# Kernel optimization log

Hardware: AMD Instinct MI355X
Metric: run time of the kernel (lower is better)

Reference implementation:

```python
import math
import jax
import jax.numpy as jnp
from jax import lax

D_MODEL = 1024
BATCH = 16
SEQ = 2048
DEPTH = 2

GRID_W = 64
CTX_LEN = 256
EXPAND = 2
D_INNER = EXPAND * D_MODEL
A_HEADS = 8
A_HEAD_DIM = 64
A_V_DIM = 2 * A_HEAD_DIM
A_WIDTH = A_HEADS * A_V_DIM
POOL_WIDTH = D_INNER - A_WIDTH
POOL_WINDOWS = (2, 4, 8, 16)
POOL_GROUP = POOL_WIDTH // len(POOL_WINDOWS)
A_SPLITS = (A_WIDTH, 2 * A_WIDTH, 3 * A_WIDTH, 3 * A_WIDTH + POOL_WIDTH)
A_IN_COLS = 3 * A_WIDTH + POOL_WIDTH + D_INNER
Q_BLOCK = 128
ROPE_THETA = 10000.0
H_ORDER = 2
H_WIDTH = D_INNER
H_IN_COLS = (H_ORDER + 1) * H_WIDTH + D_INNER
SHORT_CONV = 3
FILTER_EMB = 33
FILTER_BANDS = (FILTER_EMB - 1) // 2
FILTER_HIDDEN = 64
DECAY_TARGET = 1e-2
FAST_DECAY_PCT = 0.3
SLOW_DECAY_PCT = 1.5
RMS_EPS = 1e-6
SUBLN_EPS = 1e-5
N_EVEN = (DEPTH + 1) // 2
N_ODD = DEPTH // 2


def rmsnorm(x, g, eps=RMS_EPS):
    xf = x.astype(jnp.float32)
    y = xf * lax.rsqrt(jnp.mean(xf * xf, axis=-1, keepdims=True) + eps)
    return (y * g.astype(jnp.float32)).astype(x.dtype)


def _ada(cond, w, b):
    return jnp.split(jax.nn.silu(cond) @ w + b, 3, axis=-1)


def _modulate(x, g, shift, scale):
    return rmsnorm(x, g) * (1 + scale) + shift


def _ctx_read_later(i):
    return any(j % 2 == 0 for j in range(i + 1, DEPTH))


def axial_rope_tables(rows, dtype):
    row = jnp.repeat(jnp.arange(rows), GRID_W).astype(jnp.float32)
    col = jnp.tile(jnp.arange(GRID_W), rows).astype(jnp.float32)
    half = A_HEAD_DIM // 2
    inv = ROPE_THETA ** (-jnp.arange(0, half, 2, dtype=jnp.float32) / half)
    ar, ac = row[:, None] * inv, col[:, None] * inv
    ang = jnp.concatenate([ar, ar, ac, ac], axis=-1)
    return jnp.cos(ang).astype(dtype), jnp.sin(ang).astype(dtype)


def apply_rope(t, cos, sin):
    r1, r2, c1, c2 = jnp.split(t, 4, axis=-1)
    rot = jnp.concatenate([-r2, r1, -c2, c1], axis=-1)
    return t * cos[:, None, :] + rot * sin[:, None, :]


def _split_heads_qk(t, cos=None, sin=None):
    b, n = t.shape[:2]
    t = t.reshape(b, n, 2 * A_HEADS, A_HEAD_DIM)
    if cos is not None:
        t = apply_rope(t, cos, sin)
    return t.reshape(b, n, A_HEADS, 2, A_HEAD_DIM)


def diff_attention(q, k, v, lam):
    s = jnp.einsum('bqhid,bkhid->bhiqk', q, k).astype(jnp.float32) * (A_HEAD_DIM ** -0.5)
    p = jax.nn.softmax(s, axis=-1)
    a = p[:, :, 0] - lam * p[:, :, 1]
    return jnp.einsum('bhqk,bkhe->bqhe', a.astype(v.dtype), v)


def blocked_diff_attention(q, k, v, lam):
    b, n = q.shape[:2]
    nb = n // Q_BLOCK
    qb = q.reshape(b, nb, Q_BLOCK, *q.shape[2:]).swapaxes(0, 1)
    ob = lax.map(lambda qi: diff_attention(qi, k, v, lam), qb)
    return ob.swapaxes(0, 1).reshape(b, n, *ob.shape[3:])


def multiscale_pool(p, pool_w, pool_scale):
    n = p.shape[1]
    pf = p.astype(jnp.float32)
    cs = jnp.concatenate([jnp.zeros_like(pf[:, :1]), jnp.cumsum(pf, axis=1)], axis=1)
    t = jnp.arange(n)
    outs = []
    for gi, win in enumerate(POOL_WINDOWS):
        lo = jnp.clip(t - win // 2, 0, n)
        hi = jnp.clip(t + win - win // 2, 0, n)
        sl = slice(gi * POOL_GROUP, (gi + 1) * POOL_GROUP)
        csg = cs[..., sl]
        mean = (csg[:, hi] - csg[:, lo]) / (hi - lo).astype(jnp.float32)[:, None]
        outs.append(mean - pf[..., sl])
    m = jnp.stack(outs, axis=2).astype(p.dtype)
    y = jnp.einsum('blgc,gcd->blgd', m, pool_w).reshape(p.shape)
    return y * pool_scale


def _diffpool_out(o, p, g, subln_g, pool_w, pool_scale, w_out, lam_init):
    o = rmsnorm(o, subln_g, SUBLN_EPS) * (1.0 - lam_init)
    o = o.reshape(*o.shape[:2], A_WIDTH)
    y = jnp.concatenate([o, multiscale_pool(p, pool_w, pool_scale)], axis=-1)
    return (y * jax.nn.silu(g)) @ w_out


def diffpool_layer(h_lat, h_ctx, cos, sin, w_in, lq1, lk1, lq2, lk2, subln_g, pool_w, pool_scale,
                   w_out, lam_init, update_ctx):
    f32 = jnp.float32
    lam = (jnp.exp(jnp.sum(lq1.astype(f32) * lk1.astype(f32)))
           - jnp.exp(jnp.sum(lq2.astype(f32) * lk2.astype(f32))) + lam_init)
    q, k, v, p, g = jnp.split(h_lat @ w_in, A_SPLITS, axis=-1)
    q = _split_heads_qk(q, cos, sin)
    k = _split_heads_qk(k, cos, sin)
    v = v.reshape(*v.shape[:2], A_HEADS, A_V_DIM)
    if update_ctx:
        q_c, k_c, v_c, p_c, g_c = jnp.split(h_ctx @ w_in, A_SPLITS, axis=-1)
    else:
        k_c, v_c = jnp.split(h_ctx @ w_in[:, A_WIDTH:3 * A_WIDTH], 2, axis=-1)
    k_c = _split_heads_qk(k_c)
    v_c = v_c.reshape(*v_c.shape[:2], A_HEADS, A_V_DIM)
    k_all = jnp.concatenate([k_c, k], axis=1)
    v_all = jnp.concatenate([v_c, v], axis=1)
    o = blocked_diff_attention(q, k_all, v_all, lam)
    y_lat = _diffpool_out(o, p, g, subln_g, pool_w, pool_scale, w_out, lam_init)
    y_ctx = None
    if update_ctx:
        o_c = diff_attention(_split_heads_qk(q_c), k_c, v_c, lam)
        y_ctx = _diffpool_out(o_c, p_c, g_c, subln_g, pool_w, pool_scale, w_out, lam_init)
    return y_lat, y_ctx


def short_conv(u, w, b):
    n = u.shape[1]
    pad = SHORT_CONV // 2
    up = jnp.pad(u, ((0, 0), (pad, SHORT_CONV - 1 - pad), (0, 0)))
    y = b
    for j in range(SHORT_CONV):
        y = y + up[:, j:j + n] * w[j]
    return y


def hyena_filters(n, w0, b0, f0, w1, b1, f1, w2, b2, f2, wout):
    f32 = jnp.float32
    t = jnp.linspace(0.0, 1.0, n, dtype=f32)[:, None]
    w = 2.0 * math.pi * jnp.arange(n, dtype=f32)[:, None] / n
    bands = jnp.linspace(1e-4, FILTER_BANDS - 1, FILTER_BANDS, dtype=f32)[None, :]
    z = jnp.concatenate([t, jnp.cos(bands * w), -jnp.sin(bands * w)], axis=-1)
    h = jnp.sin(f0.astype(f32) * (z @ w0.astype(f32) + b0.astype(f32)))
    h = jnp.sin(f1.astype(f32) * (h @ w1.astype(f32) + b1.astype(f32)))
    h = jnp.sin(f2.astype(f32) * (h @ w2.astype(f32) + b2.astype(f32)))
    h = (h @ wout.astype(f32)).reshape(n, H_ORDER, 2, H_WIDTH)
    max_decay = math.log(DECAY_TARGET) / FAST_DECAY_PCT
    min_decay = math.log(DECAY_TARGET) / SLOW_DECAY_PCT
    deltas = jnp.linspace(min_decay, max_decay, H_WIDTH, dtype=f32)
    decay = jnp.exp(-t * jnp.abs(deltas))
    h = h * decay[:, None, None, :]
    fwd, bwd = h[:, :, 0], h[:, :, 1]
    g = jnp.concatenate([fwd, jnp.zeros_like(fwd[:1]), bwd[1:][::-1]], axis=0)
    return jnp.fft.rfft(g, axis=0)


def long_conv(u, gf, bias):
    n = u.shape[1]
    uf32 = u.astype(jnp.float32)
    uf = jnp.fft.rfft(uf32, n=2 * n, axis=1)
    y = jnp.fft.irfft(uf * gf[None], n=2 * n, axis=1)[:, :n]
    return (y + uf32 * bias.astype(jnp.float32)).astype(u.dtype)


def hyena_mixer(h, w_in, conv_w, conv_b, w0, b0, f0, w1, b1, f1, w2, b2, f2, wout, fbias, w_out):
    proj = h @ w_in
    u = short_conv(proj[..., :(H_ORDER + 1) * H_WIDTH], conv_w, conv_b)
    gate = proj[..., (H_ORDER + 1) * H_WIDTH:]
    v, x1, x2 = jnp.split(u, H_ORDER + 1, axis=-1)
    gf = hyena_filters(h.shape[1], w0, b0, f0, w1, b1, f1, w2, b2, f2, wout)
    z = x1 * long_conv(v, gf[:, 0], fbias[0])
    z = x2 * long_conv(z, gf[:, 1], fbias[1])
    return (z * jax.nn.silu(gate)) @ w_out


def setup_inputs(seed: int = 0) -> dict:
    key = jax.random.key(seed)
    ks = iter(jax.random.split(key, 40))
    nrm = lambda shape, s: jax.random.normal(next(ks), shape, jnp.float32) * s
    D, E, FH = D_MODEL, D_INNER, FILTER_HIDDEN
    return {
        'x': nrm((BATCH, SEQ, D), 1.0),
        'c': nrm((BATCH, D), 1.0),
        'ctx': nrm((BATCH, CTX_LEN, D), 1.0),
        'c_ctx': nrm((D,), 1.0),
        'norm_g': 1.0 + nrm((DEPTH, D), 0.02),
        'ada_w': nrm((DEPTH, D, 3 * D), 0.2 * D ** -0.5),
        'ada_b': nrm((DEPTH, 3 * D), 0.02),
        'final_g': 1.0 + nrm((D,), 0.02),
        'a_w_in': nrm((N_EVEN, D, A_IN_COLS), D ** -0.5),
        'a_lam_q1': nrm((N_EVEN, A_HEAD_DIM), 0.1),
        'a_lam_k1': nrm((N_EVEN, A_HEAD_DIM), 0.1),
        'a_lam_q2': nrm((N_EVEN, A_HEAD_DIM), 0.1),
        'a_lam_k2': nrm((N_EVEN, A_HEAD_DIM), 0.1),
        'a_subln_g': 1.0 + nrm((N_EVEN, A_V_DIM), 0.02),
        'a_pool_w': nrm((N_EVEN, len(POOL_WINDOWS), POOL_GROUP, POOL_GROUP), POOL_GROUP ** -0.5),
        'a_pool_scale': 0.5 + nrm((N_EVEN, POOL_WIDTH), 0.05),
        'a_w_out': nrm((N_EVEN, E, D), E ** -0.5),
        'h_w_in': nrm((N_ODD, D, H_IN_COLS), D ** -0.5),
        'h_conv_w': nrm((N_ODD, SHORT_CONV, (H_ORDER + 1) * H_WIDTH), SHORT_CONV ** -0.5),
        'h_conv_b': nrm((N_ODD, (H_ORDER + 1) * H_WIDTH), 0.02),
        'h_filt_w0': nrm((N_ODD, FILTER_EMB, FH), FILTER_EMB ** -0.5),
        'h_filt_b0': nrm((N_ODD, FH), 0.1),
        'h_filt_f0': 1.0 + nrm((N_ODD, FH), 0.1),
        'h_filt_w1': nrm((N_ODD, FH, FH), FH ** -0.5),
        'h_filt_b1': nrm((N_ODD, FH), 0.1),
        'h_filt_f1': 1.0 + nrm((N_ODD, FH), 0.1),
        'h_filt_w2': nrm((N_ODD, FH, FH), FH ** -0.5),
        'h_filt_b2': nrm((N_ODD, FH), 0.1),
        'h_filt_f2': 1.0 + nrm((N_ODD, FH), 0.1),
        'h_filt_wout': nrm((N_ODD, FH, 2 * H_ORDER * H_WIDTH), 0.02),
        'h_filt_bias': nrm((N_ODD, H_ORDER, H_WIDTH), 0.5),
        'h_w_out': nrm((N_ODD, E, D), E ** -0.5),
    }


def reference(x, c, ctx, c_ctx, norm_g, ada_w, ada_b, final_g, a_w_in, a_lam_q1, a_lam_k1, a_lam_q2,
              a_lam_k2, a_subln_g, a_pool_w, a_pool_scale, a_w_out, h_w_in, h_conv_w, h_conv_b,
# ... rest of the reference not shown
```

## Files before the change

kernel.hip:

```cpp
#include <hip/hip_runtime.h>
#include <hip/hip_cooperative_groups.h>
#include <cstdio>
#include <cstdint>
namespace cg = cooperative_groups;

#define DI __device__ __forceinline__
#define LAS __attribute__((address_space(3)))
typedef unsigned short u16;
typedef short bf16x8 __attribute__((ext_vector_type(8)));
typedef float f32x4 __attribute__((ext_vector_type(4)));
typedef float f32x2 __attribute__((ext_vector_type(2)));
typedef float f32x16 __attribute__((ext_vector_type(16)));
typedef unsigned u32x4 __attribute__((ext_vector_type(4)));
typedef unsigned u32x2 __attribute__((ext_vector_type(2)));
typedef __bf16 bf16x2_t __attribute__((ext_vector_type(2)));

DI unsigned pk2(float lo, float hi) { bf16x2_t v = __builtin_convertvector((f32x2){lo, hi}, bf16x2_t); return __builtin_bit_cast(unsigned, v); }
DI float bflo(unsigned w) { return __uint_as_float(w << 16); }
DI float bfhi(unsigned w) { return __uint_as_float(w & 0xffff0000u); }
DI float bf1(u16 h) { return __uint_as_float(((unsigned)h) << 16); }
DI float silu_f(float v) { return v * __builtin_amdgcn_rcpf(1.f + __builtin_amdgcn_exp2f(-1.4426950408889634f * v)); }
template <int M> DI float swz_xor(float v) { return __int_as_float(__builtin_amdgcn_ds_swizzle(__float_as_int(v), 0x1f | (M << 10))); }
DI float wave_sum(float v) {
  v += swz_xor<1>(v); v += swz_xor<2>(v); v += swz_xor<4>(v); v += swz_xor<8>(v); v += swz_xor<16>(v);
  return __uint_as_float(__builtin_amdgcn_readlane(__float_as_uint(v), 0)) + __uint_as_float(__builtin_amdgcn_readlane(__float_as_uint(v), 32));
}
DI float bperm(int idx4, float v) { return __int_as_float(__builtin_amdgcn_ds_bpermute(idx4, __float_as_int(v))); }

DI int lane_id() { int l; asm volatile("v_mbcnt_lo_u32_b32 %0, -1, 0\n\tv_mbcnt_hi_u32_b32 %0, -1, %0" : "=v"(l)); return l; }
#define OTID(wv) ((wv) * 64 + lane_id())
DI void gsync(unsigned* bar, unsigned target, int wv) {
  __syncthreads();
  if (wv == 0 && lane_id() == 0) {
    __hip_atomic_fetch_add(bar, 1u, __ATOMIC_RELEASE, __HIP_MEMORY_SCOPE_AGENT);
    while (__hip_atomic_load(bar, __ATOMIC_RELAXED, __HIP_MEMORY_SCOPE_AGENT) < target) __builtin_amdgcn_s_sleep(2);
    __builtin_amdgcn_fence(__ATOMIC_ACQUIRE, "agent");
  }
  __syncthreads();
}
constexpr int NB = 16, SEQ = 2048, DM = 1024, NTOK = NB * SEQ, CTXL = 256, NCTX = NB * CTXL, KALL = SEQ + CTXL;
constexpr size_t MB = 1024 * 1024;
constexpr size_t WS_ROPE = 4096;
constexpr size_t WS_GATE = 16384;
constexpr size_t WS_KPART = 147456;
constexpr size_t WS_ADAP = 256 * 1024;
constexpr size_t WS_H3 = 4 * MB;
constexpr size_t WS_WA = 5 * MB;
constexpr size_t WS_WAO = 17 * MB;
constexpr size_t WS_PW = 21 * MB;
constexpr size_t WS_WH = 22 * MB;
constexpr size_t WS_WHO = 38 * MB;
constexpr size_t WS_F = 42 * MB;
constexpr size_t WS_H = 74 * MB;
constexpr size_t WS_L = 138 * MB;
constexpr size_t WS_HC = WS_L;
constexpr size_t WS_K = WS_L + 8 * MB;
constexpr size_t WS_VT = WS_K + 72 * MB;
constexpr size_t WS_G = WS_VT + 72 * MB;
constexpr size_t WS_UT = WS_L;
constexpr size_t WS_ZT = WS_L + 128 * MB;
constexpr size_t WS_Z = WS_H;
constexpr size_t WS_END = 418 * MB;

struct Params { const float* in[32]; float* out; unsigned char* ws; };
enum { I_X = 0, I_C, I_CTX, I_CCTX, I_NORMG, I_ADAW, I_ADAB, I_FINALG, I_AWIN, I_LQ1, I_LK1, I_LQ2, I_LK2, I_SUBLN, I_POOLW, I_POOLS, I_AWOUT,
       I_HWIN, I_CONVW, I_CONVB, I_FW0, I_FB0, I_FF0, I_FW1, I_FB1, I_FF1, I_FW2, I_FB2, I_FF2, I_FWOUT, I_FBIAS, I_HWOUT };

namespace pg8 {
constexpr int BM = 256, BK = 64, HALF = 128, HTB = HALF * BK * 2, STAGE_BYTES = 8 * HTB, NXCD = 8, WGM = 8;
DI int lds_byte(int r, int c) { const int st = (r >> 4) * 2 + (c >> 5), rr = r & 15, cc = c & 31, ob = rr * 64 + cc * 2; return st * 1024 + (ob ^ (((ob >> 9) & 1) << 5)); }
DI void stage_rc(int b, int& R, int& C) { const int st = b / 1024, sb = b % 1024, swz = sb ^ (((sb >> 9) & 1) << 5); R = (st >> 1) * 16 + swz / 64; C = (st & 1) * 32 + (swz % 64) / 2; }
DI int perm32(int rho) { const int n = rho >> 4, i = rho & 15; return 8 * (i >> 2) + 4 * n + (i & 3); }
struct Unit { int pm, pn; };
struct Gemm { const u16* A; const u16* Bt; int M, N, K, lda, ldb; };
struct StaticOrder {
  int nM, nN, nwg, G, c;
  DI void init(int M, int N, int G_, int c_) { nM = M / BM; nN = N / BM; nwg = nM * nN; G = G_; c = c_; }
  DI bool next(int i, Unit& u) const {
    const long L = (long)i * G + c; if (L >= nwg) return false;
    int wgid = (int)L; { const int q = nwg / NXCD, r = nwg % NXCD, xcd = wgid % NXCD, off = wgid / NXCD; wgid = (xcd < r ? xcd * (q + 1) : r * (q + 1) + (xcd - r) * q) + off; }
    const int nig = WGM * nN, gid = wgid / nig, fm = gid * WGM, gsz = (nM - fm) < WGM ? (nM - fm) : WGM;
    u.pm = fm + ((wgid % nig) % gsz); u.pn = (wgid % nig) / gsz; return true;
  }
};
template <class Epi>
DI void gemm_phase(LAS unsigned char* lds, const Gemm g, const StaticOrder& S, const Epi& E, int wv) {
  const int wid = wv, lane = lane_id(), tid = wid * 64 + lane, wr = wid >> 2, wc = wid & 3, fr = lane & 15, fq = lane >> 4;
  const int K = g.K, nt = K / BK;
  unsigned voffA[2], voffB[2];
#pragma unroll
  for (int i = 0; i < 2; ++i) { int R, C; stage_rc(tid * 16 + i * 8192, R, C); const int Rb = Epi::PERM ? ((R & ~31) + perm32(R & 31)) : R;
    voffA[i] = (unsigned)(R * g.lda + C) * 2u; voffB[i] = (unsigned)(Rb * g.ldb + C) * 2u; }
  const size_t kstep = (size_t)(BK * 2);
  const size_t hstepA = (size_t)HALF * g.lda * 2, hstepB = (size_t)HALF * g.ldb * 2;
  const size_t tstepA = 2 * hstepA, tstepB = 2 * hstepB;
  const unsigned ldsw = (unsigned)wid * 1024u;
  const int aoff = lds_byte(wr * 64 + fr, fq * 8), boff = lds_byte(wc * 32 + fr, fq * 8);
#define PG8_SA(b, h) (((b) * 2 + (h)) * HTB)
#define PG8_SB(b, h) ((4 + (b) * 2 + (h)) * HTB)
#define PG8_STAGE(bufoff, gbase, voff) do { _Pragma("unroll") for (int _i = 0; _i < 2; ++_i) \
    __builtin_amdgcn_global_load_lds((const unsigned*)((const char*)(gbase) + (voff)[_i]), (LAS unsigned*)(lds + (bufoff) + ldsw + _i * 8192), 16, 0, 0); } while (0)
#define PG8_LDA(dst, b, h) do { _Pragma("unroll") for (int m = 0; m < 4; ++m) _Pragma("unroll") for (int k = 0; k < 2; ++k) dst[m][k] = *(const LAS bf16x8*)(lds + PG8_SA(b, h) + aoff + m * 2048 + k * 1024); } while (0)
#define PG8_LDB(dst, b, h) do { _Pragma("unroll") for (int n = 0; n < 2; ++n) _Pragma("unroll") for (int k = 0; k < 2; ++k) dst[n][k] = *(const LAS bf16x8*)(lds + PG8_SB(b, h) + boff + n * 2048 + k * 1024); } while (0)
#define PG8_MMA(ai, bj, At, Bt) do { __builtin_amdgcn_s_setprio(1); _Pragma("unroll") for (int m = 0; m < 4; ++m) _Pragma("unroll") for (int n = 0; n < 2; ++n) _Pragma("unroll") for (int k = 0; k < 2; ++k) \
    acc[ai][bj][m][n] = __builtin_amdgcn_mfma_f32_16x16x32_bf16(Bt[n][k], At[m][k], acc[ai][bj][m][n], 0, 0, 0); __builtin_amdgcn_s_setprio(0); } while (0)
#define PG8_WAIT_V(n) asm volatile("s_waitcnt vmcnt(" #n ")" ::: "memory")
#define PG8_WAIT_L(n) asm volatile("s_waitcnt lgkmcnt(" #n ")" ::: "memory")
#define PG8_BAR __builtin_amdgcn_s_barrier()
#define PG8_SCHED __builtin_amdgcn_sched_barrier(0)
  Unit cur, nxt; int ui = 0;
  if (!S.next(0, cur)) return;
  f32x4 acc[2][2][4][2];
#pragma unroll
  for (int a = 0; a < 2; ++a)
#pragma unroll
    for (int b = 0; b < 2; ++b)
#pragma unroll
      for (int m = 0; m < 4; ++m)
#pragma unroll
        for (int n = 0; n < 2; ++n) acc[a][b][m][n] = (f32x4){0.f, 0.f, 0.f, 0.f};
  bf16x8 At[4][2], B0[2][2], B1[2][2];
  const char* cA = (const char*)g.A + (size_t)cur.pm * tstepA; const char* cB = (const char*)g.Bt + (size_t)cur.pn * tstepB;
  PG8_STAGE(PG8_SB(0, 0), cB, voffB); PG8_STAGE(PG8_SA(0, 0), cA, voffA); PG8_STAGE(PG8_SB(0, 1), cB + hstepB, voffB); PG8_STAGE(PG8_SA(0, 1), cA + hstepA, voffA);
  if (wr == 1) PG8_BAR;
  PG8_WAIT_V(4); PG8_BAR;
  PG8_STAGE(PG8_SB(1, 0), cB + kstep, voffB); PG8_STAGE(PG8_SA(1, 0), cA + kstep, voffA); PG8_STAGE(PG8_SB(1, 1), cB + hstepB + kstep, voffB);
  PG8_WAIT_V(6); PG8_BAR;
  for (;;) {
    const bool has_next = S.next(ui + 1, nxt);
    const char* nA = has_next ? (const char*)g.A + (size_t)nxt.pm * tstepA : cA; const char* nB = has_next ? (const char*)g.Bt + (size_t)nxt.pn * tstepB : cB;
    for (int t = 0; t < nt; t += 2) {
      const bool last = (t == nt - 2);
      const char* a1 = cA + (size_t)(t + 1) * kstep;
      const char* a2 = last ? nA : cA + (size_t)(t + 2) * kstep; const char* b2 = last ? nB : cB + (size_t)(t + 2) * kstep;
      const char* a3 = a2 + kstep; const char* b3 = b2 + kstep;
      PG8_LDB(B0, 0, 0); PG8_SCHED; PG8_LDA(At, 0, 0); PG8_STAGE(PG8_SA(1, 1), a1 + hstepA, voffA);
      PG8_WAIT_L(8); PG8_BAR; PG8_WAIT_L(0); PG8_MMA(0, 0, At, B0); PG8_BAR; PG8_SCHED;
      PG8_LDB(B1, 0, 1); PG8_STAGE(PG8_SB(0, 0), b2, voffB);
      PG8_BAR; PG8_WAIT_L(0); PG8_MMA(0, 1, At, B1); PG8_BAR;
      PG8_LDA(At, 0, 1); PG8_STAGE(PG8_SA(0, 0), a2, voffA);
      PG8_BAR; PG8_WAIT_L(0); PG8_MMA(1, 0, At, B0); PG8_BAR; PG8_SCHED;
      PG8_STAGE(PG8_SB(0, 1), b2 + hstepB, voffB);
      PG8_WAIT_V(6); PG8_BAR; PG8_MMA(1, 1, At, B1); PG8_BAR;
      PG8_LDB(B0, 1, 0); PG8_SCHED; PG8_LDA(At, 1, 0); PG8_STAGE(PG8_SA(0, 1), a2 + hstepA, voffA);
      PG8_WAIT_L(8); PG8_BAR; PG8_WAIT_L(0); PG8_MMA(0, 0, At, B0); PG8_BAR; PG8_SCHED;
// ... 110 lines not shown
  DI void operator()(const AccT& acc, const Unit& u, int wr, int wc, int fr, int fq) const {
    const int f0 = u.pm * 256 + wr * 64 + fr;
#pragma unroll
    for (int ai = 0; ai < 2; ++ai)
#pragma unroll
      for (int m = 0; m < 4; ++m) {
        const int f = f0 + ai * 128 + m * 16;
#pragma unroll
        for (int bj = 0; bj < 2; ++bj) {
          const int tok = u.pn * 256 + bj * 128 + wc * 32 + 8 * fq, b = tok >> shift, t = tok & ((1 << shift) - 1);
          *(u32x4*)(Vt + ((size_t)(b * 8 + (f >> 7)) * 128 + (f & 127)) * KALL + toff + t) = pack8(acc[ai][bj][m][0], acc[ai][bj][m][1]);
        }
      }
  }
};
struct EpiCtxK {
  static constexpr bool PERM = true;
  u16* K; unsigned* kpart;
  DI void operator()(const AccT& acc, const Unit& u, int wr, int wc, int fr, int fq) const {
    const int row0 = u.pm * 256 + wr * 64 + fr;
    float nmax[2] = {0.f, 0.f};
#pragma unroll
    for (int ai = 0; ai < 2; ++ai)
#pragma unroll
      for (int m = 0; m < 4; ++m) {
        const int row = row0 + ai * 128 + m * 16, b = row >> 8, t = row & 255;
#pragma unroll
        for (int bj = 0; bj < 2; ++bj) {
          const int col = u.pn * 256 + bj * 128 + wc * 32 + 8 * fq, sh = col >> 6, d = col & 63;
          const f32x4 o0 = acc[ai][bj][m][0], o1 = acc[ai][bj][m][1];
          nmax[bj] = fmaxf(nmax[bj], (o0[0] * o0[0] + o0[1] * o0[1]) + (o0[2] * o0[2] + o0[3] * o0[3]) + (o1[0] * o1[0] + o1[1] * o1[1]) + (o1[2] * o1[2] + o1[3] * o1[3]));
          *(u32x4*)(K + ((size_t)(b * 16 + sh) * KALL + t) * 64 + d) = pack8(o0, o1);
        }
      }
    const int b = u.pm;
#pragma unroll
    for (int bj = 0; bj < 2; ++bj) { const int sh = (u.pn * 256 + bj * 128 + wc * 32) >> 6;
      atomicMax(kpart + (b * 16 + sh) * 8 + (wc & 1) * 4 + fq, __float_as_uint(nmax[bj] * 1.02f)); }
  }
};
struct EpiPool {
  static constexpr bool PERM = true;
  u16* G; const float* pscale; int grp;
  DI void operator()(const AccT& acc, const Unit& u, int wr, int wc, int fr, int fq) const {
    const int row0 = u.pm * 256 + wr * 64 + fr;
#pragma unroll
    for (int bj = 0; bj < 2; ++bj) {
      const int col = grp * 256 + bj * 128 + wc * 32 + 8 * fq;
      const f32x4 ps0 = *(const f32x4*)(pscale + col), ps1 = *(const f32x4*)(pscale + col + 4);
#pragma unroll
      for (int ai = 0; ai < 2; ++ai)
#pragma unroll
        for (int m = 0; m < 4; ++m) {
          const int row = row0 + ai * 128 + m * 16;
          u16* p = G + (size_t)row * 2048 + 1024 + col;
          const u32x4 gv = *(const u32x4*)p;
          f32x4 g0 = {bflo(gv.x), bfhi(gv.x), bflo(gv.y), bfhi(gv.y)}, g1 = {bflo(gv.z), bfhi(gv.z), bflo(gv.w), bfhi(gv.w)};
          *(u32x4*)p = pack8(acc[ai][bj][m][0] * ps0 * g0, acc[ai][bj][m][1] * ps1 * g1);
        }
    }
  }
};
struct EpiResid {
  static constexpr bool PERM = false;
  const float* src; float* dst; const float* gate;
  DI void operator()(const AccT& acc, const Unit& u, int wr, int wc, int fr, int fq) const {
    const int row0 = u.pm * 256 + wr * 64 + fr, col0 = u.pn * 256 + wc * 32 + 4 * fq, b = (u.pm * 256) >> 11;
#pragma unroll
    for (int bj = 0; bj < 2; ++bj)
#pragma unroll
      for (int n = 0; n < 2; ++n) {
        const int col = col0 + bj * 128 + n * 16;
        const f32x4 gt = *(const f32x4*)(gate + b * 1024 + col);
#pragma unroll
        for (int ai = 0; ai < 2; ++ai)
#pragma unroll
          for (int m = 0; m < 4; ++m) {
            const size_t o = (size_t)(row0 + ai * 128 + m * 16) * 1024 + col;
            *(f32x4*)(dst + o) = *(const f32x4*)(src + o) + gt * acc[ai][bj][m][n];
          }
      }
  }
};
struct EpiPlain {
  static constexpr bool PERM = true;
  u16* O; int ldc;
  DI void operator()(const AccT& acc, const Unit& u, int wr, int wc, int fr, int fq) const {
    const int row0 = u.pm * 256 + wr * 64 + fr, col0 = u.pn * 256 + wc * 32 + 8 * fq;
#pragma unroll
    for (int ai = 0; ai < 2; ++ai)
#pragma unroll
      for (int m = 0; m < 4; ++m)
#pragma unroll
        for (int bj = 0; bj < 2; ++bj)
          *(u32x4*)(O + (size_t)(row0 + ai * 128 + m * 16) * ldc + col0 + bj * 128) = pack8(acc[ai][bj][m][0], acc[ai][bj][m][1]);
  }
};

template <class Epi>
DI void run_gemm(int wv, LAS unsigned char* lds, const u16* A, int lda, const u16* Bt, int ldb, int M, int N, int K, int coff, const Epi& E) {
  asm volatile("" : "+s"(K));
  pg8::Gemm g; g.A = A; g.Bt = Bt; g.M = M; g.N = N; g.K = K; g.lda = lda; g.ldb = ldb;
  pg8::StaticOrder S; S.init(M, N, (int)gridDim.x, (int)((blockIdx.x + coff) % gridDim.x));
  pg8::gemm_phase<Epi>(lds, g, S, E, wv);
  __syncthreads();
}

DI void tr_item(const float* W, int K, int N, u16* WT, int k0, int n0, int drow0, LAS float* scr, int lane) {
#pragma unroll
  for (int i = 0; i < 32; ++i) { const int kk = 2 * i + (lane >> 5); scr[kk * 33 + (lane & 31)] = W[(size_t)(k0 + kk) * N + n0 + (lane & 31)]; }
  __builtin_amdgcn_wave_barrier();
  const int c = lane & 7;
#pragma unroll
  for (int j = 0; j < 4; ++j) { const int n = (lane >> 3) + 8 * j; const LAS float* s = scr + (8 * c) * 33 + n;
    u32x4 o; o.x = pk2(s[0 * 33], s[1 * 33]); o.y = pk2(s[2 * 33], s[3 * 33]); o.z = pk2(s[4 * 33], s[5 * 33]); o.w = pk2(s[6 * 33], s[7 * 33]);
    *(u32x4*)(WT + (size_t)(drow0 + n) * K + k0 + 8 * c) = o; }
  __builtin_amdgcn_wave_barrier();
}

DI void phase0(const Params& p, LAS unsigned char* lds, int wv) {
  const int lane = lane_id(), wave = wv, tid = wv * 64 + lane, bid = blockIdx.x, G = gridDim.x;
  unsigned char* ws = p.ws;
  {
    LAS float* sc = (LAS float*)lds;
    for (int item = bid; item < 96; item += G) {
      const int l = item / 48, r2 = item % 48, ks = r2 / 6, cb = r2 % 6;
      __syncthreads();
      for (int i = tid; i < 17 * 128; i += 512) { const int rr = i >> 7, k = ks * 128 + (i & 127); const float cv = rr < 16 ? p.in[I_C][rr * 1024 + k] : p.in[I_CCTX][k]; sc[i] = silu_f(cv); }
      __syncthreads();
      const int j = cb * 512 + tid;
      float a[17];
#pragma unroll
      for (int rr = 0; rr < 17; ++rr) a[rr] = 0.f;
      const float* W = p.in[I_ADAW] + (size_t)l * 1024 * 3072 + (size_t)(ks * 128) * 3072 + j;
#pragma unroll 16
      for (int kk = 0; kk < 128; ++kk) { const float w = W[(size_t)kk * 3072];
#pragma unroll
        for (int rr = 0; rr < 17; ++rr) a[rr] += sc[rr * 128 + kk] * w; }
      float* o = (float*)(ws + WS_ADAP) + (size_t)((l * 8 + ks) * 17) * 3072 + j;
#pragma unroll
      for (int rr = 0; rr < 17; ++rr) o[(size_t)rr * 3072] = a[rr];
    }
    __syncthreads();
  }
  if (bid == G - 1) {
    float* rope = (float*)(ws + WS_ROPE);
    for (int i = tid; i < 1024; i += 512) { const int pos = i >> 4, jj = i & 15; const float inv = powf(10000.f, -(float)jj / 16.f), ang = (float)pos * inv; rope[i] = cosf(ang); rope[1024 + i] = sinf(ang); }
  }
  {
    LAS float* mw = (LAS float*)(lds + 71680);
    __syncthreads();
#pragma unroll
    for (int q = 0; q < 5; ++q) { const int i = tid + 512 * q; if (i < 2112) mw[i] = p.in[I_FW0][i]; }
#pragma unroll
    for (int q = 0; q < 8; ++q) { const int i = tid + 512 * q; mw[2112 + i] = p.in[I_FW1][i]; mw[6208 + i] = p.in[I_FW2][i]; }
    __syncthreads();
    for (int t = bid * 8 + wave; t < SEQ; t += G * 8) {
      const float tl = (float)t / 2047.f, w = 6.283185307179586f * (float)t / 2048.f;
      float zv = 0.f;
      if (lane == 0) zv = tl;
      else if (lane < 33) { const int i = (lane - 1) & 15; const float band = 1e-4f + (float)i * ((15.f - 1e-4f) / 15.f); zv = lane < 17 ? cosf(band * w) : -sinf(band * w); }
      float a = 0.f;
#pragma unroll
      for (int i = 0; i < 33; ++i) a += __uint_as_float(__builtin_amdgcn_readlane(__float_as_uint(zv), i)) * mw[i * 64 + lane];
      float h = sinf(p.in[I_FF0][lane] * (a + p.in[I_FB0][lane]));
      a = 0.f;
// ... 31 lines not shown
}

DI void mod_vectors(const Params& p, int wv, int l, int r, LAS float* gs, LAS float* sh, float* gate_out) {
  const float* adaP = (const float*)(p.ws + WS_ADAP);
  for (int j = OTID(wv); j < 1024; j += 512) {
    float s0 = p.in[I_ADAB][l * 3072 + j], s1 = p.in[I_ADAB][l * 3072 + 1024 + j], s2 = p.in[I_ADAB][l * 3072 + 2048 + j];
#pragma unroll
    for (int ks = 0; ks < 8; ++ks) { const float* a = adaP + (size_t)((l * 8 + ks) * 17 + r) * 3072 + j; s0 += a[0]; s1 += a[1024]; s2 += a[2048]; }
    sh[j] = s0; gs[j] = p.in[I_NORMG][l * 1024 + j] * (1.f + s1);
    if (gate_out) gate_out[j] = s2;
  }
}
DI void mod_row(const float* xrow, u16* orow, const LAS float* gs, const LAS float* sh, int lane) {
  f32x4 v[4]; float ss = 0.f;
#pragma unroll
  for (int j = 0; j < 4; ++j) { v[j] = *(const f32x4*)(xrow + 4 * lane + 256 * j); ss += (v[j][0] * v[j][0] + v[j][1] * v[j][1]) + (v[j][2] * v[j][2] + v[j][3] * v[j][3]); }
  const float rstd = rsqrtf(wave_sum(ss) * (1.f / 1024.f) + 1e-6f);
#pragma unroll
  for (int j = 0; j < 4; ++j) {
    const int c = 4 * lane + 256 * j;
    const f32x4 g4 = *(const LAS f32x4*)(gs + c), s4 = *(const LAS f32x4*)(sh + c);
    const f32x4 o = v[j] * rstd * g4 + s4;
    u32x2 w; w.x = pk2(o[0], o[1]); w.y = pk2(o[2], o[3]);
    *(u32x2*)(orow + c) = w;
  }
}

DI void phase1(const Params& p, LAS unsigned char* lds, int wv) {
  const int lane = lane_id(), wave = wv, tid = wv * 64 + lane, bid = blockIdx.x, G = gridDim.x;
  unsigned char* ws = p.ws;
  {
    const float* H3 = (const float*)(ws + WS_H3);
    const float* wout = p.in[I_FWOUT];
    u16* F = (u16*)(ws + WS_F);
    const float mind = -3.0701134573253945f, maxd = -15.350567286626973f;
    LAS float* Hs = (LAS float*)lds;
    LAS float* Wl = (LAS float*)(lds + 16384) + wave * 2048;
    for (int it = bid; it < 1024; it += G) {
      const int tb = it & 31, cs = it >> 5, t = tb * 64 + lane, colb = cs * 256 + wave * 32, dir = (colb >> 11) & 1, o = colb >> 12;
      __syncthreads();
#pragma unroll
      for (int q = 0; q < 2; ++q) { const int idx = tid + 512 * q, tt = idx >> 4, j4 = idx & 15;
        const f32x4 h4 = *(const f32x4*)(H3 + (size_t)(tb * 64 + tt) * 64 + j4 * 4);
        Hs[(4 * j4) * 64 + tt] = h4[0]; Hs[(4 * j4 + 1) * 64 + tt] = h4[1]; Hs[(4 * j4 + 2) * 64 + tt] = h4[2]; Hs[(4 * j4 + 3) * 64 + tt] = h4[3]; }
#pragma unroll
      for (int q = 0; q < 8; ++q) { const int j = q * 8 + (lane >> 3), c4 = lane & 7;
        *(LAS f32x4*)(Wl + j * 32 + c4 * 4) = *(const f32x4*)(wout + (size_t)j * 8192 + colb + c4 * 4); }
      __syncthreads();
      f32x4 acc[8];
#pragma unroll
      for (int c = 0; c < 8; ++c) acc[c] = (f32x4){0.f, 0.f, 0.f, 0.f};
#pragma unroll 4
      for (int j = 0; j < 64; ++j) {
        const float h = Hs[j * 64 + lane];
#pragma unroll
        for (int c = 0; c < 8; ++c) acc[c] += h * *(const LAS f32x4*)(Wl + j * 32 + c * 4);
      }
      const float tl = (float)t / 2047.f;
#pragma unroll
      for (int c = 0; c < 8; ++c)
#pragma unroll
        for (int e = 0; e < 4; ++e) {
          const int cch = (colb + c * 4 + e) & 2047;
          const float delta = fabsf(mind + (float)cch * ((maxd - mind) / 2047.f));
          const float val = acc[c][e] * expf(-tl * delta);
          u16* Fr = F + (size_t)(cch * 2 + o) * 4096;
          const int idx = dir == 0 ? 2047 - t : (t > 0 ? 2047 + t : 4095);
          Fr[idx] = (dir == 1 && t == 0) ? (u16)0 : (u16)(pk2(val, 0.f) & 0xffffu);
        }
    }
  }
  __syncthreads();
#pragma unroll 1
  for (int g = 0; g < 4; ++g) { EpiPlain E; E.O = (u16*)(ws + WS_WA) + (size_t)(2048 + g * 256) * 1024; E.ldc = 1024;
    run_gemm(wv, lds, (const u16*)(ws + WS_PW) + g * 65536, 256, (const u16*)(ws + WS_G) + g * 256, 1024, 256, 1024, 256, 256 - 4 * g, E); }
  {
    LAS float* gs = (LAS float*)lds; LAS float* sh = gs + 1024; LAS float* gsc = sh + 1024; LAS float* shc = gsc + 1024;
    const int b = bid >> 4;
    float* gate = (float*)(ws + WS_GATE);
    __syncthreads();
    mod_vectors(p, wv, 0, b, gs, sh, (bid & 15) == 0 ? gate + b * 1024 : nullptr);
    mod_vectors(p, wv, 0, 16, gsc, shc, nullptr);
    __syncthreads();
    for (int i = 0; i < 16; ++i) { const int row = bid * 128 + wave * 16 + i; mod_row(p.in[I_X] + (size_t)row * 1024, (u16*)(ws + WS_H) + (size_t)row * 1024, gs, sh, lane); }
    for (int i = 0; i < 2; ++i) { const int row = bid * 16 + wave * 2 + i; mod_row(p.in[I_CTX] + (size_t)row * 1024, (u16*)(ws + WS_HC) + (size_t)row * 1024, gsc, shc, lane); }
    __syncthreads();
  }
}

DI void pool_means(const Params& p, int wv) {
  const u16* P = (const u16*)((unsigned char*)p.out + 64 * MB);
  u16* G = (u16*)(p.ws + WS_G); const float* pscale = p.in[I_POOLS];
  for (int gid = blockIdx.x * 512 + OTID(wv); gid < NB * 64 * 128; gid += gridDim.x * 512) {
    const int ch = gid & 127, r = (gid >> 7) & 63, b = gid >> 13, gi = ch >> 5, hw = 1 << gi;
    const u16* base = P + (size_t)b * SEQ * 1024 + ch * 8;
    const int t0 = r * 32;
    const f32x4 ps0 = *(const f32x4*)(pscale + ch * 8), ps1 = *(const f32x4*)(pscale + ch * 8 + 4);
    float s[8];
#pragma unroll
    for (int e = 0; e < 8; ++e) s[e] = 0.f;
    for (int q = t0 - hw; q < t0 + hw; ++q) if (q >= 0 && q < SEQ) { const u32x4 v = *(const u32x4*)(base + (size_t)q * 1024);
      s[0] += bflo(v.x); s[1] += bfhi(v.x); s[2] += bflo(v.y); s[3] += bfhi(v.y); s[4] += bflo(v.z); s[5] += bfhi(v.z); s[6] += bflo(v.w); s[7] += bfhi(v.w); }
#pragma unroll 4
    for (int t = t0; t < t0 + 32; ++t) {
      const int lo = max(t - hw, 0), hi = min(t + hw, SEQ);
      const float inv = 1.f / (float)(hi - lo);
      const u32x4 c = *(const u32x4*)(base + (size_t)t * 1024);
      u16* gp = G + ((size_t)b * SEQ + t) * 2048 + 1024 + ch * 8;
      const u32x4 gv = *(const u32x4*)gp;
      u32x4 o;
      o.x = pk2((s[0] * inv - bflo(c.x)) * ps0[0] * bflo(gv.x), (s[1] * inv - bfhi(c.x)) * ps0[1] * bfhi(gv.x)); o.y = pk2((s[2] * inv - bflo(c.y)) * ps0[2] * bflo(gv.y), (s[3] * inv - bfhi(c.y)) * ps0[3] * bfhi(gv.y));
      o.z = pk2((s[4] * inv - bflo(c.z)) * ps1[0] * bflo(gv.z), (s[5] * inv - bfhi(c.z)) * ps1[1] * bfhi(gv.z)); o.w = pk2((s[6] * inv - bflo(c.w)) * ps1[2] * bflo(gv.w), (s[7] * inv - bfhi(c.w)) * ps1[3] * bfhi(gv.w));
      *(u32x4*)gp = o;
      if (t + hw < SEQ) { const u32x4 v = *(const u32x4*)(base + (size_t)(t + hw) * 1024);
        s[0] += bflo(v.x); s[1] += bfhi(v.x); s[2] += bflo(v.y); s[3] += bfhi(v.y); s[4] += bflo(v.z); s[5] += bfhi(v.z); s[6] += bflo(v.w); s[7] += bfhi(v.w); }
      if (t - hw >= 0) { const u32x4 v = *(const u32x4*)(base + (size_t)(t - hw) * 1024);
        s[0] -= bflo(v.x); s[1] -= bfhi(v.x); s[2] -= bflo(v.y); s[3] -= bfhi(v.y); s[4] -= bflo(v.z); s[5] -= bfhi(v.z); s[6] -= bflo(v.w); s[7] -= bfhi(v.w); }
    }
  }
}

constexpr int AT_KSTR = 144, AT_VSTR = 136, AT_K1 = 9216, AT_V = 18432, AT_STAGE = 35840;
#define MFMA32(a, b, c) __builtin_amdgcn_mfma_f32_32x32x16_bf16((a), (b), (c), 0, 0, 0)
template <bool ZS> DI void att_tile(const LAS unsigned char* st, int sub, int ql, int hh, const bf16x8 (&qf)[4], float nshift, f32x16 (&O)[4], float& l) {
  const LAS unsigned char* kb_ = st + sub * AT_K1 + ql * AT_KSTR + 16 * hh;
  const LAS unsigned char* vb_ = st + AT_V + ql * AT_VSTR + 8 * hh;
  f32x16 S[2];
#pragma unroll
  for (int kb = 0; kb < 2; ++kb) {
#pragma unroll
    for (int r = 0; r < 16; ++r) S[kb][r] = ZS ? 0.f : nshift;
#pragma unroll
    for (int ks = 0; ks < 4; ++ks) { const bf16x8 kf = *(const LAS bf16x8*)(kb_ + kb * (32 * AT_KSTR) + ks * 32); S[kb] = MFMA32(kf, qf[ks], S[kb]); }
  }
  float ps = 0.f;
#pragma unroll
  for (int kb = 0; kb < 2; ++kb)
#pragma unroll
    for (int r = 0; r < 16; ++r) { const float e = __builtin_amdgcn_exp2f(S[kb][r]); S[kb][r] = e; ps += e; }
  l += ps;
#pragma unroll
  for (int kb = 0; kb < 2; ++kb)
#pragma unroll
    for (int s2 = 0; s2 < 2; ++s2) {
      u32x4 pw; pw.x = pk2(S[kb][8 * s2], S[kb][8 * s2 + 1]); pw.y = pk2(S[kb][8 * s2 + 2], S[kb][8 * s2 + 3]); pw.z = pk2(S[kb][8 * s2 + 4], S[kb][8 * s2 + 5]); pw.w = pk2(S[kb][8 * s2 + 6], S[kb][8 * s2 + 7]);
      const bf16x8 pf = __builtin_bit_cast(bf16x8, pw);
#pragma unroll
      for (int blk = 0; blk < 4; ++blk) {
        const LAS unsigned char* va = vb_ + blk * (32 * AT_VSTR) + (32 * kb + 16 * s2) * 2;
        const u32x2 lo = *(const LAS u32x2*)va, hi = *(const LAS u32x2*)(va + 16);
        const u32x4 vw = {lo.x, lo.y, hi.x, hi.y};
        O[blk] = MFMA32(__builtin_bit_cast(bf16x8, vw), pf, O[blk]);
      }
    }
}
DI void attention_phase(const Params& p, LAS unsigned char* lds, int wv, bool dry = false) {
  const int lane = lane_id(), tid = wv * 64 + lane;
  const int sub = wv >> 2, qg = wv & 3, ql = lane & 31, hh = lane >> 5, px = (lane ^ 32) * 4;
  const u16* Qb = (const u16*)p.out; const u16* Kb = (const u16*)(p.ws + WS_K); const u16* Vtb = (const u16*)(p.ws + WS_VT); u16* G = (u16*)(p.ws + WS_G);
  float lam;
  { const float a = p.in[I_LQ1][lane] * p.in[I_LK1][lane], b2 = p.in[I_LQ2][lane] * p.in[I_LK2][lane]; lam = expf(wave_sum(a)) - expf(wave_sum(b2)) + 0.2f; }
  const int krow = tid >> 3, kc = tid & 7;
  const unsigned koff = (unsigned)(krow * 128 + kc * 16), voff = (unsigned)(krow * (KALL * 2) + kc * 16);
  for (int it = 0; it < 8; ++it) {
    const int xj = blockIdx.x >> 3, bh = it * 16 + (blockIdx.x & 7) * 2 + (xj >> 4), qblk = xj & 15, b = bh >> 3, h = bh & 7;
    const char* kbase = (const char*)(Kb + (size_t)(b * 16 + 2 * h) * KALL * 64);
// ... 194 lines not shown
      for (int a = 0; a < 16; ++a) {
        const int t = 256 * wv + 16 * a + 4 * kq;
        u32x2 o; o.x = pk2(acc[a][0], acc[a][1]); o.y = pk2(acc[a][2], acc[a][3]);
        *(LAS u32x2*)(lds + b * CV_USTR + t * 2) = o;
        acc[a] = (f32x4){0.f, 0.f, 0.f, 0.f};
      } }
    { const int t2 = wv * 64 + lane_id();
      conv_load_filter(F + (size_t)(c * 2 + 1) * 4096, FLw, t2);
      conv_load_row(Ut + (size_t)(1024 + cc) * NTOK, Ut + (size_t)(1536 + cc) * NTOK, lds + CV_X, cw[4096 + c], cw[6144 + 4096 + c], cw[2 * 6144 + 4096 + c], cbp[4096 + c], t2); }
    __syncthreads();
    toeplitz_mma(acc, FLw, lds, wv, lane);
    {
      const int l2 = lane_id(), b = l2 & 15, kq = l2 >> 4;
      const float bias = fb[2048 + c];
#pragma unroll
      for (int a = 0; a < 16; ++a) {
        const int t = 256 * wv + 16 * a + 4 * kq;
        const u32x2 uu = *(const LAS u32x2*)(lds + b * CV_USTR + t * 2), xx = *(const LAS u32x2*)(lds + CV_X + b * CV_USTR + t * 2);
        const f32x4 z4 = {bflo(uu.x), bfhi(uu.x), bflo(uu.y), bfhi(uu.y)}, x4 = {bflo(xx.x), bfhi(xx.x), bflo(xx.y), bfhi(xx.y)};
        const f32x4 r = x4 * (acc[a] + bias * z4);
        u32x2 o; o.x = pk2(r[0], r[1]); o.y = pk2(r[2], r[3]);
        *(LAS u32x2*)(lds + CV_X + b * CV_USTR + t * 2) = o;
      }
    }
    __syncthreads();
    { const int t2 = wv * 64 + lane_id();
      u16* zrow = Zt + (size_t)c * NTOK;
#pragma unroll
      for (int kj = 0; kj < 8; ++kj) { const int k = t2 + 512 * kj, b = k >> 8, t0 = (k & 255) * 8;
        *(u32x4*)(zrow + (size_t)k * 8) = *(const LAS u32x4*)(lds + CV_X + b * CV_USTR + t0 * 2); } }
  }
  __syncthreads();
}

DI void transpose_phase(const Params& p, LAS unsigned char* lds, int wv) {
  const int lane = lane_id(), wave = wv;
  const u16* Zt = (const u16*)(p.ws + WS_ZT); u16* Z = (u16*)(p.ws + WS_Z);
  LAS unsigned char* scr = lds + wave * (64 * 144);
  for (int it = blockIdx.x * 8 + wave; it < 32 * 512; it += gridDim.x * 8) {
    const int cb = it & 31, tb = it >> 5, c0 = cb * 64, tok0 = tb * 64;
#pragma unroll
    for (int i = 0; i < 8; ++i) { const int cr = (lane >> 3) + 8 * i, tc = lane & 7;
      *(LAS u32x4*)(scr + cr * 144 + tc * 16) = *(const u32x4*)(Zt + (size_t)(c0 + cr) * NTOK + tok0 + tc * 8); }
    __builtin_amdgcn_wave_barrier();
#pragma unroll
    for (int i = 0; i < 8; ++i) { const int tk = (lane >> 3) + 8 * i, cc = lane & 7;
      const LAS u16* s = (const LAS u16*)(scr + (cc * 8) * 144 + tk * 2);
      u32x4 o;
      o.x = (unsigned)s[0] | ((unsigned)s[72] << 16); o.y = (unsigned)s[144] | ((unsigned)s[216] << 16);
      o.z = (unsigned)s[288] | ((unsigned)s[360] << 16); o.w = (unsigned)s[432] | ((unsigned)s[504] << 16);
      *(u32x4*)(Z + (size_t)(tok0 + tk) * 2048 + c0 + cc * 8) = o; }
    __builtin_amdgcn_wave_barrier();
  }
}

#define GS() do { ep += gridDim.x; gsync(bar, ep, wv); } while (0)
__global__ void __launch_bounds__(512, 2) fwd_megakernel(Params p) {
  extern __shared__ __attribute__((aligned(16))) unsigned char shm[];
  LAS unsigned char* lds = (LAS unsigned char*)shm;
  const int wv = __builtin_amdgcn_readfirstlane((int)threadIdx.x >> 6);
  cg::this_grid().sync();
  unsigned char* ws = p.ws;
  unsigned* bar = (unsigned*)ws; unsigned ep = 0;
  const int bid = blockIdx.x;
  u16* Qb = (u16*)p.out; u16* Pb = (u16*)((unsigned char*)p.out + 64 * MB);
  float* gate = (float*)(ws + WS_GATE);

  phase0(p, lds, wv);
  GS();
  phase1(p, lds, wv);
  GS();
  { EpiL0Main E; E.Q = Qb; E.K = (u16*)(ws + WS_K); E.P = Pb; E.G = (u16*)(ws + WS_G); E.rope = (const float*)(ws + WS_ROPE); E.kpart = (unsigned*)(ws + WS_KPART);
    run_gemm(wv, lds, (const u16*)(ws + WS_H), 1024, (const u16*)(ws + WS_WA), 1024, NTOK, 5120, 1024, 0, E);
#ifdef REP_G0
    run_gemm(wv, lds, (const u16*)(ws + WS_H), 1024, (const u16*)(ws + WS_WA), 1024, NTOK, 5120, 1024, 0, E);
#endif
  }
  { EpiVt E; E.Vt = (u16*)(ws + WS_VT); E.shift = 11; E.toff = CTXL;
    run_gemm(wv, lds, (const u16*)(ws + WS_WA) + (size_t)5120 * 1024, 1024, (const u16*)(ws + WS_H), 1024, 1024, NTOK, 1024, 0, E); }
  { EpiCtxK E; E.K = (u16*)(ws + WS_K); E.kpart = (unsigned*)(ws + WS_KPART);
    run_gemm(wv, lds, (const u16*)(ws + WS_HC), 1024, (const u16*)(ws + WS_WA) + (size_t)1024 * 1024, 1024, NCTX, 1024, 1024, 0, E); }
  { EpiVt E; E.Vt = (u16*)(ws + WS_VT); E.shift = 8; E.toff = 0;
    run_gemm(wv, lds, (const u16*)(ws + WS_WA) + (size_t)5120 * 1024, 1024, (const u16*)(ws + WS_HC), 1024, 1024, NCTX, 1024, 192, E); }
  GS();
  pool_means(p, wv);
#ifdef REP_ATT
  attention_phase(p, lds, wv, true);
#endif
  attention_phase(p, lds, wv);
  GS();
  { EpiResid E; E.src = p.in[I_X]; E.dst = p.out; E.gate = gate;
    run_gemm(wv, lds, (const u16*)(ws + WS_G), 2048, (const u16*)(ws + WS_WAO), 2048, NTOK, 1024, 2048, 0, E); }
  GS();
  {
    const int lane = lane_id(), wave = wv;
    LAS float* gs = (LAS float*)lds; LAS float* sh = gs + 1024;
    const int b = bid >> 4;
    mod_vectors(p, wv, 1, b, gs, sh, (bid & 15) == 0 ? gate + 16384 + b * 1024 : nullptr);
    __syncthreads();
    for (int i = 0; i < 16; ++i) { const int row = bid * 128 + wave * 16 + i; mod_row(p.out + (size_t)row * 1024, (u16*)(ws + WS_H) + (size_t)row * 1024, gs, sh, lane); }
    __syncthreads();
  }
  GS();
  for (int grp = 0; grp < 4; ++grp) {
    { EpiPlain E; E.O = (u16*)(ws + WS_UT); E.ldc = NTOK;
      run_gemm(wv, lds, (const u16*)(ws + WS_WH) + (size_t)grp * 2048 * 1024, 1024, (const u16*)(ws + WS_H), 1024, 2048, NTOK, 1024, 0, E);
#ifdef REP_G1
      run_gemm(wv, lds, (const u16*)(ws + WS_WH) + (size_t)grp * 2048 * 1024, 1024, (const u16*)(ws + WS_H), 1024, 2048, NTOK, 1024, 0, E);
#endif
    }
    GS();
    conv_phase(p, lds, grp, wv);
#ifdef REP_CONV
    conv_phase(p, lds, grp, wv);
#endif
    GS();
  }
  transpose_phase(p, lds, wv);
  GS();
  { EpiResid E; E.src = p.out; E.dst = p.out; E.gate = gate + 16384;
    run_gemm(wv, lds, (const u16*)(ws + WS_Z), 2048, (const u16*)(ws + WS_WHO), 2048, NTOK, 1024, 2048, 0, E); }
  GS();
  const int lane = lane_id(), wave = wv;
  for (int i = 0; i < 16; ++i) {
    const int row = bid * 128 + wave * 16 + i; float* xr = p.out + (size_t)row * 1024;
    f32x4 v[4]; float ss = 0.f;
#pragma unroll
    for (int j = 0; j < 4; ++j) { v[j] = *(const f32x4*)(xr + 4 * lane + 256 * j); ss += (v[j][0] * v[j][0] + v[j][1] * v[j][1]) + (v[j][2] * v[j][2] + v[j][3] * v[j][3]); }
    const float rstd = rsqrtf(wave_sum(ss) * (1.f / 1024.f) + 1e-6f);
#pragma unroll
    for (int j = 0; j < 4; ++j) { const f32x4 g4 = *(const f32x4*)(p.in[I_FINALG] + 4 * lane + 256 * j); *(f32x4*)(xr + 4 * lane + 256 * j) = v[j] * rstd * g4; }
  }
}

constexpr int LDS_BYTES = 148480;

extern "C" void kernel_launch(void* const* d_in, const int* in_sizes, int n_in, void* d_out, int out_size, void* d_ws, size_t ws_size, hipStream_t stream) {
  static int grid_blocks = 0;
  if (grid_blocks == 0) {
    if (n_in != 32 || out_size != NTOK * DM || ws_size < WS_END) { fprintf(stderr, "kernel_launch: unexpected shapes (n_in %d out %d ws %zu)\n", n_in, out_size, ws_size); grid_blocks = -1; return; }
    int dev = 0, cus = 0, per_cu = 0;
    hipGetDevice(&dev);
    hipDeviceGetAttribute(&cus, hipDeviceAttributeMultiprocessorCount, dev);
    if (hipFuncSetAttribute((const void*)fwd_megakernel, hipFuncAttributeMaxDynamicSharedMemorySize, LDS_BYTES) != hipSuccess) { fprintf(stderr, "hipFuncSetAttribute failed\n"); grid_blocks = -1; return; }
    hipOccupancyMaxActiveBlocksPerMultiprocessor(&per_cu, (const void*)fwd_megakernel, 512, LDS_BYTES);
    if (per_cu < 1 || cus < 256) { fprintf(stderr, "occupancy %d cus %d\n", per_cu, cus); grid_blocks = -1; return; }
    grid_blocks = 256;
  }
  if (grid_blocks < 0) return;
  if (hipMemsetAsync(d_ws, 0, WS_KPART + 8192, stream) != hipSuccess) { fprintf(stderr, "memset failed\n"); return; }
  Params p{};
  for (int i = 0; i < 32; ++i) p.in[i] = (const float*)d_in[i];
  p.out = (float*)d_out; p.ws = (unsigned char*)d_ws;
  void* args[] = {&p};
  hipError_t e = hipLaunchCooperativeKernel((void*)fwd_megakernel, dim3(grid_blocks), dim3(512), args, LDS_BYTES, stream);
  if (e != hipSuccess) fprintf(stderr, "cooperative launch failed: %s\n", hipGetErrorString(e));
}
```

Before: 3.271 ms.

## Fuse layer-1 RMSNorm modulation into residual GEMM epilogue and hyena input GEMM

```diff
diff --git a/kernel.hip b/kernel.hip
--- a/kernel.hip
+++ b/kernel.hip
@@ -43,6 +43,9 @@
 constexpr size_t WS_ROPE = 4096;
 constexpr size_t WS_GATE = 16384;
 constexpr size_t WS_KPART = 147456;
+constexpr size_t WS_GS1 = 155648;
+constexpr size_t WS_SH1B = 4 * MB + 512 * 1024;
+constexpr size_t WS_CVEC = 21 * MB + 512 * 1024;
 constexpr size_t WS_ADAP = 256 * 1024;
 constexpr size_t WS_H3 = 4 * MB;
 constexpr size_t WS_WA = 5 * MB;
@@ -60,7 +63,8 @@
 constexpr size_t WS_UT = WS_L;
 constexpr size_t WS_ZT = WS_L + 128 * MB;
 constexpr size_t WS_Z = WS_H;
-constexpr size_t WS_END = 418 * MB;
+constexpr size_t WS_ROWSS = 420 * MB;
+constexpr size_t WS_END = 421 * MB;
 
 struct Params { const float* in[32]; float* out; unsigned char* ws; };
 enum { I_X = 0, I_C, I_CTX, I_CCTX, I_NORMG, I_ADAW, I_ADAB, I_FINALG, I_AWIN, I_LQ1, I_LK1, I_LQ2, I_LK2, I_SUBLN, I_POOLW, I_POOLS, I_AWOUT,
@@ -337,6 +341,81 @@
       }
   }
 };
+struct EpiResidX {
+  static constexpr bool PERM = false;
+  const float* src; float* dst; const float* gate; const float* gs1; u16* xg; float* rowss;
+  DI void operator()(const AccT& acc, const Unit& u, int wr, int wc, int fr, int fq) const {
+    const int row0 = u.pm * 256 + wr * 64 + fr, col0 = u.pn * 256 + wc * 32 + 4 * fq, b = (u.pm * 256) >> 11;
+    float ss[2][4];
+#pragma unroll
+    for (int ai = 0; ai < 2; ++ai)
+#pragma unroll
+      for (int m = 0; m < 4; ++m) ss[ai][m] = 0.f;
+#pragma unroll
+    for (int bj = 0; bj < 2; ++bj)
+#pragma unroll
+      for (int n = 0; n < 2; ++n) {
+        const int col = col0 + bj * 128 + n * 16;
+        const f32x4 gt = *(const f32x4*)(gate + b * 1024 + col), g1 = *(const f32x4*)(gs1 + b * 1024 + col);
+#pragma unroll
+        for (int ai = 0; ai < 2; ++ai)
+#pragma unroll
+          for (int m = 0; m < 4; ++m) {
+            const size_t o = (size_t)(row0 + ai * 128 + m * 16) * 1024 + col;
+            const f32x4 v = *(const f32x4*)(src + o) + gt * acc[ai][bj][m][n];
+            *(f32x4*)(dst + o) = v;
+            ss[ai][m] += (v[0] * v[0] + v[1] * v[1]) + (v[2] * v[2] + v[3] * v[3]);
+            const f32x4 w = v * g1;
+            u32x2 pw; pw.x = pk2(w[0], w[1]); pw.y = pk2(w[2], w[3]);
+            *(u32x2*)(xg + o) = pw;
+          }
+      }
+    const int ln = fq * 16 + fr, p16 = (ln ^ 16) * 4, p32 = (ln ^ 32) * 4;
+#pragma unroll
+    for (int ai = 0; ai < 2; ++ai)
+#pragma unroll
+      for (int m = 0; m < 4; ++m) {
+        float t = ss[ai][m]; t += bperm(p16, t); t += bperm(p32, t);
+        if (fq == 0) atomicAdd(rowss + row0 + ai * 128 + m * 16, t);
+      }
+  }
+};
+struct EpiCvec {
+  static constexpr bool PERM = false;
+  float* cvec;
+  DI void operator()(const AccT& acc, const Unit& u, int wr, int wc, int fr, int fq) const {
+    if (wr != 0) return;
+    const int col0 = u.pn * 256 + wc * 32 + 4 * fq;
+#pragma unroll
+    for (int bj = 0; bj < 2; ++bj)
+#pragma unroll
+      for (int n = 0; n < 2; ++n) *(f32x4*)(cvec + (size_t)fr * 8192 + col0 + bj * 128 + n * 16) = acc[0][bj][0][n];
+  }
+};
+struct EpiG1 {
+  static constexpr bool PERM = true;
+  u16* O; int ldc; const float* rowss; const float* cvec; int fbase;
+  DI void operator()(const AccT& acc, const Unit& u, int wr, int wc, int fr, int fq) const {
+    const int row0 = u.pm * 256 + wr * 64 + fr, col0 = u.pn * 256 + wc * 32 + 8 * fq, b = (u.pn * 256) >> 11;
+    f32x4 r0[2], r1[2];
+#pragma unroll
+    for (int bj = 0; bj < 2; ++bj) {
+      const f32x4 a = *(const f32x4*)(rowss + col0 + bj * 128), c = *(const f32x4*)(rowss + col0 + bj * 128 + 4);
+#pragma unroll
+      for (int e = 0; e < 4; ++e) { r0[bj][e] = rsqrtf(a[e] * (1.f / 1024.f) + 1e-6f); r1[bj][e] = rsqrtf(c[e] * (1.f / 1024.f) + 1e-6f); }
+    }
+#pragma unroll
+    for (int ai = 0; ai < 2; ++ai)
+#pragma unroll
+      for (int m = 0; m < 4; ++m) {
+        const int f = row0 + ai * 128 + m * 16;
+        const float cv = cvec[(size_t)b * 8192 + fbase + f];
+#pragma unroll
+        for (int bj = 0; bj < 2; ++bj)
+          *(u32x4*)(O + (size_t)f * ldc + col0 + bj * 128) = pack8(acc[ai][bj][m][0] * r0[bj] + cv, acc[ai][bj][m][1] * r1[bj] + cv);
+      }
+  }
+};
 struct EpiPlain {
   static constexpr bool PERM = true;
   u16* O; int ldc;
@@ -534,6 +613,16 @@
     mod_vectors(p, wv, 0, b, gs, sh, (bid & 15) == 0 ? gate + b * 1024 : nullptr);
     mod_vectors(p, wv, 0, 16, gsc, shc, nullptr);
     __syncthreads();
+    if ((bid & 15) == 1) {
+      LAS float* g1 = shc + 1024; LAS float* s1 = g1 + 1024;
+      mod_vectors(p, wv, 1, b, g1, s1, gate + 16384 + b * 1024);
+      __syncthreads();
+      for (int j = tid; j < 1024; j += 512) { ((float*)(ws + WS_GS1))[b * 1024 + j] = g1[j]; ((u16*)(ws + WS_SH1B))[b * 1024 + j] = (u16)(pk2(s1[j], 0.f) & 0xffffu); }
+    }
+    if ((bid & 15) == 2) {
+      u32x4* z = (u32x4*)((u16*)(ws + WS_SH1B) + (size_t)(16 + b * 15) * 1024);
+      for (int j = tid; j < 15 * 128; j += 512) z[j] = (u32x4){0u, 0u, 0u, 0u};
+    }
     for (int i = 0; i < 16; ++i) { const int row = bid * 128 + wave * 16 + i; mod_row(p.in[I_X] + (size_t)row * 1024, (u16*)(ws + WS_H) + (size_t)row * 1024, gs, sh, lane); }
     for (int i = 0; i < 2; ++i) { const int row = bid * 16 + wave * 2 + i; mod_row(p.in[I_CTX] + (size_t)row * 1024, (u16*)(ws + WS_HC) + (size_t)row * 1024, gsc, shc, lane); }
     __syncthreads();
@@ -894,28 +983,21 @@
     run_gemm(wv, lds, (const u16*)(ws + WS_HC), 1024, (const u16*)(ws + WS_WA) + (size_t)1024 * 1024, 1024, NCTX, 1024, 1024, 0, E); }
   { EpiVt E; E.Vt = (u16*)(ws + WS_VT); E.shift = 8; E.toff = 0;
     run_gemm(wv, lds, (const u16*)(ws + WS_WA) + (size_t)5120 * 1024, 1024, (const u16*)(ws + WS_HC), 1024, 1024, NCTX, 1024, 192, E); }
+  { EpiCvec E; E.cvec = (float*)(ws + WS_CVEC);
+    run_gemm(wv, lds, (const u16*)(ws + WS_SH1B), 1024, (const u16*)(ws + WS_WH), 1024, 256, 8192, 1024, 128, E); }
   GS();
+  for (int i = bid * 512 + OTID(wv); i < NTOK; i += 256 * 512) ((float*)(ws + WS_ROWSS))[i] = 0.f;
   pool_means(p, wv);
 #ifdef REP_ATT
   attention_phase(p, lds, wv, true);
 #endif
   attention_phase(p, lds, wv);
   GS();
-  { EpiResid E; E.src = p.in[I_X]; E.dst = p.out; E.gate = gate;
+  { EpiResidX E; E.src = p.in[I_X]; E.dst = p.out; E.gate = gate; E.gs1 = (const float*)(ws + WS_GS1); E.xg = (u16*)(ws + WS_H); E.rowss = (float*)(ws + WS_ROWSS);
     run_gemm(wv, lds, (const u16*)(ws + WS_G), 2048, (const u16*)(ws + WS_WAO), 2048, NTOK, 1024, 2048, 0, E); }
   GS();
-  {
-    const int lane = lane_id(), wave = wv;
-    LAS float* gs = (LAS float*)lds; LAS float* sh = gs + 1024;
-    const int b = bid >> 4;
-    mod_vectors(p, wv, 1, b, gs, sh, (bid & 15) == 0 ? gate + 16384 + b * 1024 : nullptr);
-    __syncthreads();
-    for (int i = 0; i < 16; ++i) { const int row = bid * 128 + wave * 16 + i; mod_row(p.out + (size_t)row * 1024, (u16*)(ws + WS_H) + (size_t)row * 1024, gs, sh, lane); }
-    __syncthreads();
-  }
-  GS();
   for (int grp = 0; grp < 4; ++grp) {
-    { EpiPlain E; E.O = (u16*)(ws + WS_UT); E.ldc = NTOK;
+    { EpiG1 E; E.O = (u16*)(ws + WS_UT); E.ldc = NTOK; E.rowss = (const float*)(ws + WS_ROWSS); E.cvec = (const float*)(ws + WS_CVEC); E.fbase = grp * 2048;
       run_gemm(wv, lds, (const u16*)(ws + WS_WH) + (size_t)grp * 2048 * 1024, 1024, (const u16*)(ws + WS_H), 1024, 2048, NTOK, 1024, 0, E);
 #ifdef REP_G1
       run_gemm(wv, lds, (const u16*)(ws + WS_WH) + (size_t)grp * 2048 * 1024, 1024, (const u16*)(ws + WS_H), 1024, 2048, NTOK, 1024, 0, E);
```

Result: no change. 3.267 ms (-0.1%).
